# Performance work log

Hardware: AMD Instinct MI355X
Metric: run time of the kernel (lower is better)

## Reference

```python
import math, functools
import jax, jax.numpy as jnp
from jax import lax

D_MODEL = 1024
BATCH = 32
SEQ = 256
DEPTH = 4
DEC_BATCH = 4
DEC_SEQ = 1024
PAST_LEN = 256

GRID_W = 64
N_HEADS = 8
QK_NOPE = 64
QK_ROPE = 32
V_HEAD = 64
KV_LORA = 256
Q_LORA = 384
MLA_W = N_HEADS * V_HEAD
LRU_W = 512
LRU_BLOCKS = 8
LRU_BD = LRU_W // LRU_BLOCKS
LRU_C = 8.0
CONV_W = 4
CONV_LEFT = 2
D_FF = 2816
IN_W = Q_LORA + KV_LORA + QK_ROPE + 2 * LRU_W
IN_SPLITS = (Q_LORA, Q_LORA + KV_LORA, Q_LORA + KV_LORA + QK_ROPE, Q_LORA + KV_LORA + QK_ROPE + LRU_W)
MIX_W = MLA_W + LRU_W
N_MOD = 9
ALPHA = (2.0 * DEPTH) ** 0.25
BETA = (8.0 * DEPTH) ** -0.25
ROPE_BASE = 10000.0
ATTN_SCALE = 1.0 / math.sqrt(QK_NOPE + QK_ROPE)
Q_BLOCK = 128
LN_EPS = 1e-5
RMS_EPS = 1e-6


def layer_norm(x, g, b):
    xf = x.astype(jnp.float32)
    mu = jnp.mean(xf, axis=-1, keepdims=True)
    var = jnp.mean(jnp.square(xf - mu), axis=-1, keepdims=True)
    return ((xf - mu) * lax.rsqrt(var + LN_EPS)).astype(x.dtype) * g + b


def rms_norm(x, g):
    xf = x.astype(jnp.float32)
    ms = jnp.mean(jnp.square(xf), axis=-1, keepdims=True)
    return (xf * lax.rsqrt(ms + RMS_EPS)).astype(x.dtype) * g


def modulation(cond, w_mod, b_mod):
    m = jnp.einsum("bd,de->be", jax.nn.silu(cond), w_mod) + b_mod
    return m.reshape(cond.shape[0], N_MOD, D_MODEL)


def swiglu(h, w_up, w_down):
    u = jnp.einsum("btd,df->btf", h, w_up)
    return jnp.einsum("btf,fd->btd", jax.nn.silu(u[..., :D_FF]) * u[..., D_FF:], w_down)


def centred_dwconv(x, w, b):
    t = x.shape[1]
    xp = jnp.pad(x, ((0, 0), (CONV_LEFT, CONV_W - 1 - CONV_LEFT), (0, 0)))
    return sum(xp[:, k:k + t] * w[k] for k in range(CONV_W)) + b


def axial_rope_tables(rows, dtype):
    n_freq = QK_ROPE // 4
    inv = ROPE_BASE ** (-jnp.arange(n_freq, dtype=jnp.float32) / n_freq)
    row = jnp.repeat(jnp.arange(rows, dtype=jnp.float32), GRID_W)
    col = jnp.tile(jnp.arange(GRID_W, dtype=jnp.float32), rows)
    ang = jnp.concatenate([row[:, None] * inv, col[:, None] * inv], axis=-1)
    return jnp.cos(ang).astype(dtype), jnp.sin(ang).astype(dtype)


def apply_rope(x, cos, sin):
    half = QK_ROPE // 2
    x1, x2 = x[..., :half], x[..., half:]
    return jnp.concatenate([x1 * cos - x2 * sin, x1 * sin + x2 * cos], axis=-1)


def mixer_inputs(h, lp):
    b, t, _ = h.shape
    proj = jnp.einsum("btd,de->bte", h, lp["w_in"])
    c_q, c_kv, k_rope, u_x, u_g = jnp.split(proj, IN_SPLITS, axis=-1)
    q = jnp.einsum("btc,ce->bte", rms_norm(c_q, lp["q_norm_g"]), lp["w_uq"])
    q = q.reshape(b, t, N_HEADS, QK_NOPE + QK_ROPE)
    c_kv = rms_norm(c_kv, lp["kv_norm_g"])
    u_x = centred_dwconv(u_x, lp["conv_w"], lp["conv_b"])
    return q[..., :QK_NOPE], q[..., QK_NOPE:], c_kv, k_rope, u_x, u_g


def decompress_kv(c_kv, w_ukv):
    b, t, _ = c_kv.shape
    kv = jnp.einsum("btc,ce->bte", c_kv, w_ukv).reshape(b, t, N_HEADS, QK_NOPE + V_HEAD)
    return kv[..., :QK_NOPE], kv[..., QK_NOPE:]


def mla_attention(q_nope, q_rope, k_nope, k_rope, v):
    b, tq = q_nope.shape[:2]
    blk = math.gcd(tq, Q_BLOCK)
    nb = tq // blk

    def one_block(qs):
        qn, qr = qs
        s = jnp.einsum("bqhd,bkhd->bhqk", qn, k_nope) + jnp.einsum("bqhr,bkr->bhqk", qr, k_rope)
        p = jax.nn.softmax(s.astype(jnp.float32) * ATTN_SCALE, axis=-1).astype(v.dtype)
        return jnp.einsum("bhqk,bkhd->bqhd", p, v)

    qn_b = q_nope.reshape(b, nb, blk, N_HEADS, QK_NOPE).swapaxes(0, 1)
    qr_b = q_rope.reshape(b, nb, blk, N_HEADS, QK_ROPE).swapaxes(0, 1)
    o = lax.map(one_block, (qn_b, qr_b))
    return o.swapaxes(0, 1).reshape(b, tq, MLA_W)


def _linear_combine(e1, e2):
    a1, b1 = e1
    a2, b2 = e2
    return a1 * a2, a2 * b1 + b2


def rg_lru(x, w_a, b_a, w_x, b_x, lam, h0, reverse):
    b, t, _ = x.shape
    xb = x.reshape(b, t, LRU_BLOCKS, LRU_BD)
    r = jax.nn.sigmoid((jnp.einsum("btnd,nde->btne", xb, w_a).reshape(b, t, LRU_W) + b_a).astype(jnp.float32))
    i = jax.nn.sigmoid((jnp.einsum("btnd,nde->btne", xb, w_x).reshape(b, t, LRU_W) + b_x).astype(jnp.float32))
    log_a = -LRU_C * r * jax.nn.softplus(-lam.astype(jnp.float32))
    a = jnp.exp(log_a)
    u = jnp.sqrt(-jnp.expm1(2.0 * log_a)) * (i * x.astype(jnp.float32))
    if reverse:
        a, u = a[:, ::-1], u[:, ::-1]
    u = u.at[:, 0].add(a[:, 0] * h0.astype(jnp.float32))
    _, h = lax.associative_scan(_linear_combine, (a, u), axis=1)
    if reverse:
        h = h[:, ::-1]
    return h.astype(x.dtype)


def bidir_rg_lru(u_x, h0, lp):
    hf = rg_lru(u_x, lp["lru_w_a"][0], lp["lru_b_a"][0], lp["lru_w_x"][0], lp["lru_b_x"][0],
                lp["lru_lambda"][0], h0[:, 0], False)
    hb = rg_lru(u_x, lp["lru_w_a"][1], lp["lru_b_a"][1], lp["lru_w_x"][1], lp["lru_b_x"][1],
                lp["lru_lambda"][1], h0[:, 1], True)
    return hf, hb


def context_mixer(h, lp):
    q_nope, q_rope, c_kv, k_rope, u_x, u_g = mixer_inputs(h, lp)
    k_nope, v = decompress_kv(c_kv, lp["w_ukv"])
    att = mla_attention(q_nope, q_rope, k_nope, k_rope, v)
    h0 = jnp.zeros((h.shape[0], 2, LRU_W), jnp.float32)
    hf, hb = bidir_rg_lru(u_x, h0, lp)
    lru = (hf + hb) * jax.nn.gelu(u_g)
    y = jnp.einsum("bte,ed->btd", jnp.concatenate([att, lru], axis=-1), lp["w_o"])
    final_state = jnp.stack([hf[:, -1], hb[:, 0]], axis=1)
    return y, (c_kv, k_rope, final_state)


def latent_mixer(h, lp, ckv_ctx, krope_ctx, h0, cos, sin):
    q_nope, q_rope, c_kv, k_rope, u_x, u_g = mixer_inputs(h, lp)
    q_rope = apply_rope(q_rope, cos[None, :, None, :], sin[None, :, None, :])
    k_rope = apply_rope(k_rope, cos[None], sin[None])
    k_nope, v = decompress_kv(jnp.concatenate([ckv_ctx, c_kv], axis=1), lp["w_ukv"])
    k_rope = jnp.concatenate([krope_ctx, k_rope], axis=1)
    att = mla_attention(q_nope, q_rope, k_nope, k_rope, v)
    hf, hb = bidir_rg_lru(u_x, h0, lp)
    lru = (hf + hb) * jax.nn.gelu(u_g)
    y = jnp.einsum("bte,ed->btd", jnp.concatenate([att, lru], axis=-1), lp["w_o"])
    return y, None


def trunk_layer(x, mod, mixer, lp):
    m = [mod[:, k, None, :] for k in range(N_MOD)]
    h = x * (1 + m[1]) + m[0]
    x = layer_norm(ALPHA * x + 0.5 * m[2] * swiglu(h, lp["w_ffn_up"][0], lp["w_ffn_down"][0]),
                   lp["ln_g"][0], lp["ln_b"][0])
    h = x * (1 + m[4]) + m[3]
    y, aux = mixer(h)
    x = layer_norm(ALPHA * x + m[5] * y, lp["ln_g"][1], lp["ln_b"][1])
    h = x * (1 + m[7]) + m[6]
    x = layer_norm(ALPHA * x + 0.5 * m[8] * swiglu(h, lp["w_ffn_up"][1], lp["w_ffn_down"][1]),
                   lp["ln_g"][2], lp["ln_b"][2])
    return x, aux


def setup_inputs(seed: int = 0) -> dict:
    key = jax.random.key(seed)
    ks = iter(jax.random.split(key, 32))
    f32 = jnp.float32

    def nrm(shape, s):
        return jax.random.normal(next(ks), shape, f32) * s

    lam_u = jax.random.uniform(next(ks), (DEPTH, 2, LRU_W), f32, 0.9, 0.999)
    return {
        "x_prompt": nrm((BATCH, SEQ, D_MODEL), 1.0),
        "x_sample": nrm((DEC_BATCH, DEC_SEQ, D_MODEL), 1.0),
        "cache_ckv": nrm((DEC_BATCH, DEPTH, PAST_LEN, KV_LORA), 1.0),
        "cache_krope": nrm((DEC_BATCH, DEPTH, PAST_LEN, QK_ROPE), 1.0),
        "state_lru": nrm((DEC_BATCH, DEPTH, 2, LRU_W), 0.5),
        "c": nrm((DEC_BATCH, D_MODEL), 1.0),
        "c_ctx": nrm((D_MODEL,), 1.0),
        "w_mod": nrm((DEPTH, D_MODEL, N_MOD * D_MODEL), 0.5 * D_MODEL ** -0.5),
        "b_mod": nrm((DEPTH, N_MOD * D_MODEL), 0.02),
        "ln_g": 1.0 + nrm((DEPTH, 3, D_MODEL), 0.02),
        "ln_b": nrm((DEPTH, 3, D_MODEL), 0.02),
        "w_ffn_up": nrm((DEPTH, 2, D_MODEL, 2 * D_FF), D_MODEL ** -0.5),
        "w_ffn_down": nrm((DEPTH, 2, D_FF, D_MODEL), BETA * D_FF ** -0.5),
        "w_in": nrm((DEPTH, D_MODEL, IN_W), D_MODEL ** -0.5),
        "q_norm_g": 1.0 + nrm((DEPTH, Q_LORA), 0.02),
        "kv_norm_g": 1.0 + nrm((DEPTH, KV_LORA), 0.02),
        "w_uq": nrm((DEPTH, Q_LORA, N_HEADS * (QK_NOPE + QK_ROPE)), Q_LORA ** -0.5),
        "w_ukv": nrm((DEPTH, KV_LORA, N_HEADS * (QK_NOPE + V_HEAD)), KV_LORA ** -0.5),
        "conv_w": nrm((DEPTH, CONV_W, LRU_W), CONV_W ** -0.5),
        "conv_b": nrm((DEPTH, LRU_W), 0.02),
        "lru_w_a": nrm((DEPTH, 2, LRU_BLOCKS, LRU_BD, LRU_BD), LRU_BD ** -0.5),
        "lru_b_a": nrm((DEPTH, 2, LRU_W), 0.1),
        "lru_w_x": nrm((DEPTH, 2, LRU_BLOCKS, LRU_BD, LRU_BD), LRU_BD ** -0.5),
        "lru_b_x": nrm((DEPTH, 2, LRU_W), 0.1),
        "lru_lambda": jnp.log(lam_u) - jnp.log1p(-lam_u),
        "w_o": nrm((DEPTH, MIX_W, D_MODEL), BETA * MIX_W ** -0.5),
    }


def reference(x_prompt, x_sample, cache_ckv, cache_krope, state_lru, c, c_ctx, w_mod, b_mod,
              ln_g, ln_b, w_ffn_up, w_ffn_down, w_in, q_norm_g, kv_norm_g, w_uq, w_ukv,
              conv_w, conv_b, lru_w_a, lru_b_a, lru_w_x, lru_b_x, lru_lambda, w_o):
    rows = x_sample.shape[1] // GRID_W
    cos, sin = axial_rope_tables(rows, x_sample.dtype)
    xp, xs = x_prompt, x_sample
    ckv_out, krope_out, lru_out = [], [], []
    for l in range(DEPTH):
        lp = {
            "ln_g": ln_g[l], "ln_b": ln_b[l], "w_ffn_up": w_ffn_up[l], "w_ffn_down": w_ffn_down[l],
            "w_in": w_in[l], "q_norm_g": q_norm_g[l], "kv_norm_g": kv_norm_g[l],
            "w_uq": w_uq[l], "w_ukv": w_ukv[l], "conv_w": conv_w[l], "conv_b": conv_b[l],
            "lru_w_a": lru_w_a[l], "lru_b_a": lru_b_a[l], "lru_w_x": lru_w_x[l],
            "lru_b_x": lru_b_x[l], "lru_lambda": lru_lambda[l], "w_o": w_o[l],
        }
        mod_ctx = modulation(c_ctx[None, :], w_mod[l], b_mod[l])
        mod_lat = modulation(c, w_mod[l], b_mod[l])
        xp, (ckv, krope, st) = trunk_layer(xp, mod_ctx, functools.partial(context_mixer, lp=lp), lp)
        ckv_out.append(ckv)
        krope_out.append(krope)
        lru_out.append(st)
        lat_mixer = functools.partial(latent_mixer, lp=lp, ckv_ctx=cache_ckv[:, l],
                                      krope_ctx=cache_krope[:, l], h0=state_lru[:, l], cos=cos, sin=sin)
        xs, _ = trunk_layer(xs, mod_lat, lat_mixer, lp)
    new_cache_ckv = jnp.stack(ckv_out, axis=1)
    new_cache_krope = jnp.stack(krope_out, axis=1)
    new_state_lru = jnp.stack(lru_out, axis=1)
    return (xp, xs, new_cache_ckv, new_cache_krope, new_state_lru)
```

## Files before the change

kernel.hip:

```cpp
#include <hip/hip_runtime.h>
#include <hip/hip_bf16.h>
#include <hip/hip_cooperative_groups.h>
#include <cstdio>
namespace cg = cooperative_groups;

typedef unsigned short u16;
using bf16x8 = __attribute__((ext_vector_type(8))) short;
using f32x4 = __attribute__((ext_vector_type(4))) float;
#define DEVI __device__ __forceinline__

constexpr int D = 1024, NTOK = 12288, NCTX = 8192, DFF = 2816, NLAYER = 4;
constexpr int NKV = 13312;
constexpr int PROJ_W = 1792;
constexpr float ALPHA_F = 1.681792830507429f;
constexpr float QSCALE = 0.10206207261596577f * 1.4426950408889634f;

constexpr size_t al256(size_t x) { return (x + 255) & ~(size_t)255; }
constexpr size_t OFF_MOD = 0;
constexpr size_t OFF_ROPE = OFF_MOD + al256((size_t)4 * 5 * 9216 * 4);
constexpr size_t OFF_WUP = OFF_ROPE + al256((size_t)1024 * 32 * 4);
constexpr size_t OFF_WDN = OFF_WUP + (size_t)8 * 5632 * 1024 * 2;
constexpr size_t OFF_WIN = OFF_WDN + (size_t)8 * 1024 * 2816 * 2;
constexpr size_t OFF_WUQ = OFF_WIN + (size_t)4 * 1792 * 1024 * 2;
constexpr size_t OFF_WUKV = OFF_WUQ + (size_t)4 * 768 * 384 * 2;
constexpr size_t OFF_WG = OFF_WUKV + (size_t)4 * 1024 * 256 * 2;
constexpr size_t OFF_WO = OFF_WG + (size_t)4 * 8 * 256 * 256 * 2;
constexpr size_t OFF_XRES = OFF_WO + (size_t)4 * 1024 * 1024 * 2;
constexpr size_t OFF_H = OFF_XRES + (size_t)NTOK * 1024 * 4;
constexpr size_t OFF_ACT = OFF_H + (size_t)NTOK * 1024 * 2;
constexpr size_t OFF_V = OFF_ACT + (size_t)4 * NTOK * 512 * 4;
constexpr size_t OFF_CQN = OFF_V + (size_t)NTOK * PROJ_W * 4;
constexpr size_t OFF_CKVN = OFF_CQN + (size_t)NTOK * 384 * 2;
constexpr size_t OFF_KR = OFF_CKVN + (size_t)NKV * 256 * 2;
constexpr size_t OFF_XC = OFF_KR + (size_t)NKV * 32 * 2;
constexpr size_t OFF_XCF = OFF_XC + (size_t)NTOK * 512 * 2;
constexpr size_t OFF_Q = OFF_XCF + (size_t)NTOK * 512 * 4;
constexpr size_t OFF_KN = OFF_Q + (size_t)NTOK * 768 * 2;
constexpr size_t OFF_VT = OFF_KN + (size_t)NKV * 512 * 2;
constexpr size_t OFF_MIX = OFF_VT + (size_t)NKV * 512 * 2;
constexpr size_t OFF_HF = OFF_MIX + (size_t)NTOK * 1024 * 2;
constexpr size_t OFF_BAR = OFF_HF + (size_t)NTOK * 512 * 4;
constexpr size_t OFF_STATS = OFF_BAR + 16384;
constexpr size_t WS_NEED = OFF_STATS + (size_t)NTOK * 4 * 8;
constexpr int LNCNT_WORD = 3520;

constexpr size_t OUT_CKV = 12582912, OUT_KROPE = 20971520, OUT_STATE = 22020096;

struct P {
  const float *x_prompt, *x_sample, *cache_ckv, *cache_krope, *state_lru, *c, *c_ctx, *w_mod, *b_mod, *ln_g, *ln_b,
      *w_up, *w_down, *w_in, *qg, *kvg, *w_uq, *w_ukv, *conv_w, *conv_b, *lru_w_a, *lru_b_a, *lru_w_x, *lru_b_x,
      *lru_lambda, *w_o;
  float* out;
  char* ws;
};

extern __shared__ __attribute__((aligned(16))) u16 shm[];

typedef __bf16 bf16x2_t __attribute__((ext_vector_type(2)));
typedef float f32x2_t __attribute__((ext_vector_type(2)));
DEVI unsigned pack2(float a, float b) {
  f32x2_t v = {a, b};
  bf16x2_t r = __builtin_convertvector(v, bf16x2_t);
  return *(unsigned*)&r;
}
DEVI u16 f2bf(float f) { return (u16)(pack2(f, 0.f) & 0xffffu); }
DEVI float sigmoid_f(float x) { return __builtin_amdgcn_rcpf(1.f + __expf(-x)); }
DEVI float silu_f(float x) { return x * __builtin_amdgcn_rcpf(1.f + __expf(-x)); }
DEVI float gelu_tanh(float x) {
  float y = 0.7978845608028654f * (x + 0.044715f * x * x * x);
  float t = 1.f - 2.f * __builtin_amdgcn_rcpf(1.f + __expf(2.f * y));
  return 0.5f * x * (1.f + t);
}
DEVI int lane_asm() {
  int l;
  asm volatile("v_mbcnt_lo_u32_b32 %0, -1, 0\n\tv_mbcnt_hi_u32_b32 %0, -1, %0" : "=v"(l));
  return l;
}
DEVI int get_tid(int wv_) { return wv_ * 64 + lane_asm(); }
DEVI float shfl_xor_f(float v, int o, int lane) {
  return __int_as_float(__builtin_amdgcn_ds_bpermute((lane ^ o) << 2, __float_as_int(v)));
}
DEVI float wave_sum(float v, int lane) {
#pragma unroll
  for (int o = 32; o > 0; o >>= 1) v += shfl_xor_f(v, o, lane);
  return v;
}
typedef unsigned uint2v_t __attribute__((ext_vector_type(2)));
DEVI float rows_max(float x) {
  uint2v_t r = __builtin_amdgcn_permlane16_swap(__float_as_uint(x), __float_as_uint(x), false, false);
  x = fmaxf(__uint_as_float(r[0]), __uint_as_float(r[1]));
  r = __builtin_amdgcn_permlane32_swap(__float_as_uint(x), __float_as_uint(x), false, false);
  return fmaxf(__uint_as_float(r[0]), __uint_as_float(r[1]));
}
DEVI float rows_sum(float x) {
  uint2v_t r = __builtin_amdgcn_permlane16_swap(__float_as_uint(x), __float_as_uint(x), false, false);
  x = __uint_as_float(r[0]) + __uint_as_float(r[1]);
  r = __builtin_amdgcn_permlane32_swap(__float_as_uint(x), __float_as_uint(x), false, false);
  return __uint_as_float(r[0]) + __uint_as_float(r[1]);
}
DEVI int cond_index(int r) { return r < NCTX ? 0 : 1 + ((r - NCTX) >> 10); }

constexpr int BK = 64, TILE_B = 256 * BK * 2, STAGE_B = 2 * TILE_B;

DEVI int lds_byte(int r, int c) {
  int st = (r >> 4) * 2 + (c >> 5), ob = (r & 15) * 64 + (c & 31) * 2;
  return st * 1024 + (ob ^ (((ob >> 9) & 1) << 5));
}
DEVI void stage_rc(int b, int& R, int& C) {
  int st = b >> 10, sb = b & 1023, swz = sb ^ (((sb >> 9) & 1) << 5);
  R = (st >> 1) * 16 + swz / 64;
  C = (st & 1) * 32 + (swz % 64) / 2;
}
#define WAIT_V(n) asm volatile("s_waitcnt vmcnt(%0)" ::"n"(n) : "memory")
#define SCHED() __builtin_amdgcn_sched_barrier(0)

template <int MT>
DEVI void gemm_stage0(int wv_, const u16* __restrict__ A, int lda, const u16* __restrict__ Bt, int ldb, int brow, int bcol) {
  char* sm = (char*)shm;
  const int tid = get_tid(wv_), wid = tid >> 6, lane = tid & 63;
  const u16* Ab = A + (long)brow * lda;
  const u16* Bb = Bt + (long)bcol * ldb;
#pragma unroll
  for (int i = 0; i < 4; ++i) {
    int r, c;
    stage_rc(wid * 1024 + i * 8192 + lane * 16, r, c);
    if (i < MT / 2)
      __builtin_amdgcn_global_load_lds((const unsigned*)(Ab + (long)r * lda + c),
                                       (unsigned*)(sm + wid * 1024 + i * 8192), 16, 0, 0);
    __builtin_amdgcn_global_load_lds((const unsigned*)(Bb + (long)r * ldb + c),
                                     (unsigned*)(sm + TILE_B + wid * 1024 + i * 8192), 16, 0, 0);
  }
}

template <int MT>
DEVI void gemm_core(int wv_, const u16* __restrict__ A, int lda, const u16* __restrict__ Bt, int ldb, int K, int brow,
                    int bcol, f32x4 (&acc)[MT][4]) {
  char* sm = (char*)shm;
  const int tid = get_tid(wv_), wid = tid >> 6, lane = tid & 63, wr = wid >> 2, wc = wid & 3, fr = lane & 15,
            fq = lane >> 4;
  const u16* Ab = A + (long)brow * lda;
  const u16* Bb = Bt + (long)bcol * ldb;
  long offA[MT / 2], offB[4];
#pragma unroll
  for (int i = 0; i < 4; ++i) {
    int r, c;
    stage_rc(wid * 1024 + i * 8192 + lane * 16, r, c);
    if (i < MT / 2) offA[i] = (long)r * lda + c;
    offB[i] = (long)r * ldb + c;
  }
#define GLDS_STAGE(buf, kt)                                                                                  \
  do {                                                                                                       \
    _Pragma("unroll") for (int i = 0; i < 4; ++i) {                                                          \
      if (i < MT / 2)                                                                                        \
        __builtin_amdgcn_global_load_lds((const unsigned*)(Ab + offA[i] + (kt)*BK),                          \
                                         (unsigned*)(sm + (buf)*STAGE_B + wid * 1024 + i * 8192), 16, 0, 0); \
      __builtin_amdgcn_global_load_lds((const unsigned*)(Bb + offB[i] + (kt)*BK),                            \
                                       (unsigned*)(sm + (buf)*STAGE_B + TILE_B + wid * 1024 + i * 8192), 16, 0, 0); \
    }                                                                                                        \
  } while (0)
#pragma unroll
  for (int m = 0; m < MT; ++m)
#pragma unroll
    for (int n = 0; n < 4; ++n) acc[m][n] = f32x4{0.f, 0.f, 0.f, 0.f};
  const int nt = K / BK;
  WAIT_V(0);
  __syncthreads();
  for (int t = 0; t < nt; ++t) {
    const int cur = t & 1;
    if (t + 1 < nt) GLDS_STAGE(cur ^ 1, t + 1);
#pragma unroll
    for (int ks = 0; ks < 2; ++ks) {
      bf16x8 At[MT], Bf[4];
#pragma unroll
      for (int m = 0; m < MT; ++m)
        At[m] = *(const bf16x8*)(sm + cur * STAGE_B + lds_byte(wr * (MT * 16) + m * 16 + fr, ks * 32 + fq * 8));
#pragma unroll
      for (int n = 0; n < 4; ++n)
        Bf[n] = *(const bf16x8*)(sm + cur * STAGE_B + TILE_B + lds_byte(wc * 64 + n * 16 + fr, ks * 32 + fq * 8));
#pragma unroll
      for (int m = 0; m < MT; ++m)
#pragma unroll
        for (int n = 0; n < 4; ++n)
          acc[m][n] = __builtin_amdgcn_mfma_f32_16x16x32_bf16(At[m], Bf[n], acc[m][n], 0, 0, 0);
      SCHED();
    }
    WAIT_V(0);
    __syncthreads();
  }
}

template <int MT>
DEVI void gemm_core_pipe(int wv_, const u16* __restrict__ A, int lda, const u16* __restrict__ Bt, int ldb, int K,
                         int brow, int bcol, f32x4 (&acc)[MT][4]) {
  char* sm = (char*)shm;
  const int tid = get_tid(wv_), wid = tid >> 6, lane = tid & 63, wr = wid >> 2, wc = wid & 3, fr = lane & 15,
            fq = lane >> 4;
  const u16* Ab = A + (long)brow * lda;
  const u16* Bb = Bt + (long)bcol * ldb;
  long offA[MT / 2], offB[4];
#pragma unroll
  for (int i = 0; i < 4; ++i) {
    int r, c;
    stage_rc(wid * 1024 + i * 8192 + lane * 16, r, c);
    if (i < MT / 2) offA[i] = (long)r * lda + c;
    offB[i] = (long)r * ldb + c;
  }
  const int a_off = lds_byte(wr * (MT * 16) + fr, fq * 8);
  const int b_off = TILE_B + lds_byte(wc * 64 + fr, fq * 8);
#define RFRAG(Fa, Fb, buf, ks)                                                                              \
  do {                                                                                                      \
    _Pragma("unroll") for (int m = 0; m < MT; ++m)                                                          \
      Fa[m] = *(const bf16x8*)(sm + (buf)*STAGE_B + a_off + m * 2048 + (ks)*1024);                         \
    _Pragma("unroll") for (int n = 0; n < 4; ++n)                                                           \
      Fb[n] = *(const bf16x8*)(sm + (buf)*STAGE_B + b_off + n * 2048 + (ks)*1024);                         \
  } while (0)
#define MMAS(Fa, Fb)                                                                                        \
  do {                                                                                                      \
    _Pragma("unroll") for (int m = 0; m < MT; ++m)                                                          \
      _Pragma("unroll") for (int n = 0; n < 4; ++n)                                                         \
        acc[m][n] = __builtin_amdgcn_mfma_f32_16x16x32_bf16(Fa[m], Fb[n], acc[m][n], 0, 0, 0);             \
  } while (0)
#pragma unroll
  for (int m = 0; m < MT; ++m)
#pragma unroll
    for (int n = 0; n < 4; ++n) acc[m][n] = f32x4{0.f, 0.f, 0.f, 0.f};
  const int nt = K / BK;
  bf16x8 A0[MT], B0[4], A1[MT], B1[4];
  WAIT_V(0);
  __syncthreads();
  if (nt > 1) GLDS_STAGE(1, 1);
  RFRAG(A0, B0, 0, 0);
  SCHED();
  for (int t = 0; t < nt; ++t) {
    const int cur = t & 1;
    RFRAG(A1, B1, cur, 1);
    SCHED();
    MMAS(A0, B0);
    SCHED();
    asm volatile("s_waitcnt lgkmcnt(0)" ::: "memory");
    WAIT_V(0);
    __syncthreads();
    if (t + 1 < nt) RFRAG(A0, B0, cur ^ 1, 0);
    SCHED();
    if (t + 2 < nt) GLDS_STAGE(cur, t + 2);
    MMAS(A1, B1);
    _Pragma("unroll") for (int g = 0; g < MT / 2 + 4; ++g) {
      __builtin_amdgcn_sched_group_barrier(0x008, 3, 0);
      __builtin_amdgcn_sched_group_barrier(0x006, 6, 0);
      __builtin_amdgcn_sched_group_barrier(0x020, 1, 0);
    }
    __builtin_amdgcn_sched_group_barrier(0x008, MT * 4 - 3 * (MT / 2 + 4), 0);
    SCHED();
  }
#undef RFRAG
#undef MMAS
}

enum { K_UP = 0, K_DOWN = 1, K_IN = 2, K_Q = 3, K_KV = 4, K_GATE = 5, K_O = 6 };

struct GemmDesc {
  const u16* A;
  const u16* B;
  int lda, ldb, K, nM, nN, kind;
};

template <int kind, int MT>
DEVI void gemm_epilogue(int wv_, const P& p, int l, int sub, int pm, int pn, f32x4 (&acc)[MT][4]) {
  const int tid_ = get_tid(wv_), wid = tid_ >> 6, lane = tid_ & 63, wr = wid >> 2, wc = wid & 3, fr = lane & 15,
            fq = lane >> 4;
  char* ws = p.ws;
  const int brow = pm * (MT * 32), bcol = pn * 256;
  const int row0 = brow + wr * (MT * 16) + fq * 4;
  if constexpr (kind == K_UP) {
    u16* act = (u16*)(ws + OFF_ACT) + (size_t)row0 * DFF + pn * 128 + wc * 32 + fr * 2;
#pragma unroll
    for (int m = 0; m < MT; ++m) {
#pragma unroll
      for (int j = 0; j < 4; ++j) {
        float v0 = silu_f(acc[m][0][j]) * acc[m][2][j];
        float v1 = silu_f(acc[m][1][j]) * acc[m][3][j];
        *(unsigned*)(act + (size_t)(m * 16 + j) * DFF) = pack2(v0, v1);
      }
      SCHED();
    }
  } else if constexpr (kind == K_DOWN || kind == K_O) {
    static_assert(MT == 6, "fused LN epilogue assumes 192-row tiles");
    const int gidx = (kind == K_O) ? 5 : (sub == 0 ? 2 : 8);
    const int lnidx = (kind == K_O) ? 1 : (sub == 0 ? 0 : 2);
    const float gs = (kind == K_O) ? 1.f : 0.5f;
    const int col = bcol + wc * 64 + fr * 4;
    const float* modb = (const float*)(ws + OFF_MOD);
    float* xres = (float*)(ws + OFF_XRES);
    float* lsm = (float*)shm;
    const int rl0 = wr * 96 + fq * 4;
    const bool first_in = (kind == K_DOWN) && (l == 0) && (sub == 0);
    const float* xin_lo = p.x_prompt;
    const float* xin_hi = p.x_sample - (size_t)NCTX * 1024;
#define XSRC(row) (first_in ? ((row) < NCTX ? xin_lo : xin_hi) : (const float*)xres)
    const int ci_lo = cond_index(brow), ci_hi = cond_index(brow + 191);
    const float4 gt_lo = *(const float4*)(modb + ((size_t)(l * 5 + ci_lo) * 9 + gidx) * 1024 + col);
    const float4 gt_hi = *(const float4*)(modb + ((size_t)(l * 5 + ci_hi) * 9 + gidx) * 1024 + col);
    {
      float4 xa[4], xb[4];
      int rowv = row0;
      asm volatile("" : "+v"(rowv));
#pragma unroll
      for (int j = 0; j < 4; ++j) xa[j] = *(const float4*)(XSRC(rowv + j) + (size_t)(rowv + j) * 1024 + col);
#pragma unroll
      for (int m = 0; m < MT; ++m) {
        const int rowm = rowv;
        if (m + 1 < MT) {
          rowv += 16;
          asm volatile("" : "+v"(rowv));
#pragma unroll
          for (int j = 0; j < 4; ++j) {
            const float4 t = *(const float4*)(XSRC(rowv + j) + (size_t)(rowv + j) * 1024 + col);
            if (m & 1) xa[j] = t; else xb[j] = t;
          }
        }
#pragma unroll
        for (int j = 0; j < 4; ++j) {
          const float4 xr = (m & 1) ? xb[j] : xa[j];
          const bool lo = cond_index(rowm + j) == ci_lo;
          float v0 = ALPHA_F * xr.x + gs * (lo ? gt_lo.x : gt_hi.x) * acc[m][0][j];
          float v1 = ALPHA_F * xr.y + gs * (lo ? gt_lo.y : gt_hi.y) * acc[m][1][j];
          float v2 = ALPHA_F * xr.z + gs * (lo ? gt_lo.z : gt_hi.z) * acc[m][2][j];
          float v3 = ALPHA_F * xr.w + gs * (lo ? gt_lo.w : gt_hi.w) * acc[m][3][j];
          acc[m][0][j] = v0; acc[m][1][j] = v1; acc[m][2][j] = v2; acc[m][3][j] = v3;
          float2 pr;
          pr.x = (v0 + v1) + (v2 + v3);
          pr.y = (v0 * v0 + v1 * v1) + (v2 * v2 + v3 * v3);
          *(float2*)(lsm + ((rl0 + m * 16 + j) * 65 + wc * 16 + fr) * 2) = pr;
        }
        SCHED();
      }
    }
    __syncthreads();
    unsigned long long* stats = (unsigned long long*)(ws + OFF_STATS);
    unsigned* cnt = (unsigned*)(ws + OFF_BAR) + LNCNT_WORD + pm;
    const int rr = tid_ >> 1, hh = tid_ & 1;
// ... 163 lines not shown
          for (int n = 0; n < 4; ++n) kn[(m * 16 + j) * 512 + n * 16] = f2bf(acc[m][n][j]);
        SCHED();
      }
    } else {
      u16* vt = (u16*)(ws + OFF_VT) + vbase + (size_t)(h * 64 + fr) * Tk + key0 + wr * 128 + fq * 4;
#pragma unroll
      for (int m = 0; m < MT; ++m) {
#pragma unroll
        for (int n = 0; n < 4; ++n) {
          uint2 pk;
          pk.x = pack2(acc[m][n][0], acc[m][n][1]);
          pk.y = pack2(acc[m][n][2], acc[m][n][3]);
          *(uint2*)(vt + (size_t)(n * 16) * Tk + m * 16) = pk;
        }
        SCHED();
      }
    }
  } else if constexpr (kind == K_GATE) {
    const int ch = pn * 64 + wc * 16 + fr;
    const size_t o0 = (size_t)row0 * 512 + ch;
    uint2* au = (uint2*)(ws + OFF_ACT) + o0;
    const u16* xcb = (const u16*)(ws + OFF_XC) + o0;
    float ba[2], bx[2], sp[2];
#pragma unroll
    for (int d = 0; d < 2; ++d) {
      const int pidx = (l * 2 + d) * 512 + ch;
      ba[d] = p.lru_b_a[pidx];
      bx[d] = p.lru_b_x[pidx];
      sp[d] = -8.f * log1pf(__expf(-p.lru_lambda[pidx]));
    }
#pragma unroll
    for (int m = 0; m < MT; ++m) {
#pragma unroll
      for (int j = 0; j < 4; ++j) {
        const int idx = (m * 16 + j) * 512;
        const float xv = __uint_as_float((unsigned)xcb[idx] << 16);
        unsigned w[2];
#pragma unroll
        for (int d = 0; d < 2; ++d) {
          float rg = sigmoid_f(acc[m][d * 2][j] + ba[d]);
          float ig = sigmoid_f(acc[m][d * 2 + 1][j] + bx[d]);
          float la = rg * sp[d];
          unsigned q = (unsigned)fminf(-la * 32768.f + 0.5f, 65535.f);
          float a = __expf(-(float)q * (1.f / 32768.f));
          float mult = __builtin_amdgcn_sqrtf(fmaxf(1.f - a * a, 0.f));
          w[d] = (pack2(0.f, mult * ig * xv) & 0xffff0000u) | q;
        }
        uint2 o;
        o.x = w[0];
        o.y = w[1];
        au[idx] = o;
      }
      SCHED();
    }
  }
}

DEVI void tile_map(int Lp, int nM, int nN, int& pm, int& pn) {
  int nig = 8 * nN, gid = Lp / nig, fm = gid * 8, gsz = min(nM - fm, 8);
  int w = Lp % nig;
  pm = fm + w % gsz;
  pn = w / gsz;
}

template <int kind, int MT>
DEVI void gemm_phase(int wv_, const P& p, const u16* A, const u16* B, int lda, int ldb, int K, int nM, int nN, int l, int sub, int rot) {
  const int G = gridDim.x, bid = blockIdx.x;
  const int total = nM * nN;
  const int per = G >> 3;
  int idx = (bid & 7) * per + (bid >> 3) + rot;
  if (idx >= G) idx -= G;
  int L = idx;
  if (L >= total) return;
  int pm, pn;
  tile_map(L, nM, nN, pm, pn);
  const u16* Ap = A;
  const u16* Bp = B;
  int bcol = pn * 256;
  if constexpr (kind == K_GATE) {
    Ap = A + pn * 64;
    Bp = B + (size_t)pn * 256 * 64;
    bcol = 0;
  }
  gemm_stage0<MT>(wv_, Ap, lda, Bp, ldb, pm * (MT * 32), bcol);
  for (;;) {
    f32x4 acc[MT][4];
    if constexpr (MT == 6) gemm_core_pipe<MT>(wv_, Ap, lda, Bp, ldb, K, pm * (MT * 32), bcol, acc);
    else gemm_core<MT>(wv_, Ap, lda, Bp, ldb, K, pm * (MT * 32), bcol, acc);
    const int cpm = pm, cpn = pn;
    L += G;
    const bool more = L < total;
    if (more) {
      tile_map(L, nM, nN, pm, pn);
      Ap = A;
      Bp = B;
      bcol = pn * 256;
      if constexpr (kind == K_GATE) {
        Ap = A + pn * 64;
        Bp = B + (size_t)pn * 256 * 64;
        bcol = 0;
      }
      gemm_stage0<MT>(wv_, Ap, lda, Bp, ldb, pm * (MT * 32), bcol);
    }
    gemm_epilogue<kind, MT>(wv_, p, l, sub, cpm, cpn, acc);
    if (!more) break;
  }
  __syncthreads();
}

constexpr int CONV_TILES = 5064;
DEVI void convert_layer_tiles(int wv_, const P& p, int layer, int first, int last, int wslot, int nslots) {
  char* ws = p.ws;
  const int tid = get_tid(wv_);
  const int wid = tid >> 6, lane = tid & 63;
  u16* tl = shm + wid * (64 * 72);
  const int nq = lane & 15, kr = lane >> 4;
  for (int ti = first + wslot; ti < last; ti += nslots) {
    const float* src;
    u16* dst;
    int K, Nsrc, Np, job, local, mat;
    if (ti < 2816) { job = 0; mat = layer * 2 + (ti >= 1408); local = ti % 1408; K = 1024; Nsrc = 5632; Np = 5632; }
    else if (ti < 4224) { job = 1; mat = layer * 2 + (ti >= 3520); local = (ti - 2816) % 704; K = 2816; Nsrc = 1024; Np = 1024; }
    else if (ti < 4672) { job = 2; mat = layer; local = ti - 4224; K = 1024; Nsrc = 1696; Np = 1792; }
    else if (ti < 4744) { job = 3; mat = layer; local = ti - 4672; K = 384; Nsrc = 768; Np = 768; }
    else if (ti < 4808) { job = 4; mat = layer; local = ti - 4744; K = 256; Nsrc = 1024; Np = 1024; }
    else { job = 5; mat = layer; local = ti - 4808; K = 1024; Nsrc = 1024; Np = 1024; }
    int kt = local / (Np / 64), nt = local % (Np / 64);
    switch (job) {
      case 0: src = p.w_up; dst = (u16*)(ws + OFF_WUP); break;
      case 1: src = p.w_down; dst = (u16*)(ws + OFF_WDN); break;
      case 2: src = p.w_in; dst = (u16*)(ws + OFF_WIN); break;
      case 3: src = p.w_uq; dst = (u16*)(ws + OFF_WUQ); break;
      case 4: src = p.w_ukv; dst = (u16*)(ws + OFF_WUKV); break;
      default: src = p.w_o; dst = (u16*)(ws + OFF_WO); break;
    }
    src += (size_t)mat * K * Nsrc;
    dst += (size_t)mat * Np * K;
    const int np = nt * 64 + nq * 4;
    int sc;
    if (job == 0) {
      int j = np >> 8, w = np & 255, wcg = w >> 6, x = w & 63;
      sc = x < 32 ? j * 128 + wcg * 32 + x : 2816 + j * 128 + wcg * 32 + (x - 32);
    } else if (job == 2) {
      sc = np < 672 ? np : (np < 768 ? -1 : np - 96);
    } else sc = np;
    const float* sp = src + (size_t)(kt * 64 + kr * 4) * Nsrc + (sc >= 0 ? sc : 0);
    float4 r[4][4];
#pragma unroll
    for (int kb = 0; kb < 4; ++kb)
#pragma unroll
      for (int e = 0; e < 4; ++e) {
        float4 v = *(const float4*)(sp + (size_t)(kb * 16 + e) * Nsrc);
        if (sc < 0) v = float4{0.f, 0.f, 0.f, 0.f};
        r[kb][e] = v;
      }
    int lr0 = nq * 4, lr1 = nq * 4 + 1, lr2 = nq * 4 + 2, lr3 = nq * 4 + 3;
    if (job == 0) {
      const int hb = (nq >> 3) * 32, s0 = (nq & 7) * 4;
      lr0 = hb + (s0 >> 1);
      lr1 = hb + 16 + (s0 >> 1);
      lr2 = hb + (s0 >> 1) + 1;
      lr3 = hb + 16 + (s0 >> 1) + 1;
    } else if (job == 1 || job == 2 || job == 5) {
      lr0 = nq; lr1 = 16 + nq; lr2 = 32 + nq; lr3 = 48 + nq;
    }
#pragma unroll
    for (int kb = 0; kb < 4; ++kb) {
      const int k = kb * 16 + kr * 4;
      uint2 o;
      o.x = pack2(r[kb][0].x, r[kb][1].x); o.y = pack2(r[kb][2].x, r[kb][3].x);
      *(uint2*)(tl + lr0 * 72 + k) = o;
      o.x = pack2(r[kb][0].y, r[kb][1].y); o.y = pack2(r[kb][2].y, r[kb][3].y);
      *(uint2*)(tl + lr1 * 72 + k) = o;
      o.x = pack2(r[kb][0].z, r[kb][1].z); o.y = pack2(r[kb][2].z, r[kb][3].z);
      *(uint2*)(tl + lr2 * 72 + k) = o;
      o.x = pack2(r[kb][0].w, r[kb][1].w); o.y = pack2(r[kb][2].w, r[kb][3].w);
      *(uint2*)(tl + lr3 * 72 + k) = o;
    }
    asm volatile("s_waitcnt lgkmcnt(0)" ::: "memory");
    {
      const int seg = lane & 7, nr = lane >> 3;
#pragma unroll
      for (int j = 0; j < 8; ++j) {
        int n = j * 8 + nr;
        uint4 v = *(const uint4*)(tl + n * 72 + seg * 8);
// ... 277 lines not shown

DEVI void attn_item(int wv_, const P& p, int item) {
  const int tid = get_tid(wv_), wid = tid >> 6, lane = tid & 63, fr = lane & 15, fq = lane >> 4;
  char* ws = p.ws;
  const u16* q = (const u16*)(ws + OFF_Q);
  const u16* kn = (const u16*)(ws + OFF_KN);
  const u16* kr = (const u16*)(ws + OFF_KR);
  const u16* vt = (const u16*)(ws + OFF_VT);
  u16* mix = (u16*)(ws + OFF_MIX);
  int h, r0, rowp0, Tk;
  size_t vbase;
  if (item < 128) {
    int b = item >> 5, qb = item & 3;
    h = (item >> 2) & 7;
    r0 = NCTX + b * 1024 + qb * 256;
    rowp0 = NCTX + b * 1280;
    Tk = 1280;
    vbase = (size_t)NCTX * 512 + (size_t)b * 512 * 1280 + (size_t)h * 64 * 1280;
  } else {
    int it = item - 128, b = it >> 3;
    h = it & 7;
    r0 = b * 256;
    rowp0 = b * 256;
    Tk = 256;
    vbase = (size_t)b * 512 * 256 + (size_t)h * 64 * 256;
  }
  u16* Ks = shm;
  u16* Vs = shm + 2 * KS_ELEMS;
  bf16x8 qf[2][3];
#pragma unroll
  for (int nb = 0; nb < 2; ++nb)
#pragma unroll
    for (int ks = 0; ks < 3; ++ks)
      qf[nb][ks] = *(const bf16x8*)(q + (size_t)(r0 + wid * 32 + nb * 16 + fr) * 768 + h * 96 + ks * 32 + fq * 8);
  f32x4 o[4][2];
#pragma unroll
  for (int db = 0; db < 4; ++db)
#pragma unroll
    for (int nb = 0; nb < 2; ++nb) o[db][nb] = f32x4{0.f, 0.f, 0.f, 0.f};
  float mrun[2] = {-INFINITY, -INFINITY}, lrun[2] = {0.f, 0.f};
  const int ntile = Tk >> 6;
  uint4 gk, gv, gr;
  const int skey = tid >> 3, sseg = tid & 7;
  const int rkey = tid >> 2, rseg = tid & 3;
  auto gload = [&](int kt) {
    int k0 = kt * 64;
    gk = *(const uint4*)(kn + (size_t)(rowp0 + k0 + skey) * 512 + h * 64 + sseg * 8);
    gv = *(const uint4*)(vt + vbase + (size_t)skey * Tk + k0 + sseg * 8);
    if (tid < 256) gr = *(const uint4*)(kr + (size_t)(rowp0 + k0 + rkey) * 32 + rseg * 8);
  };
  auto lstore = [&](int buf) {
    *(uint4*)(Ks + buf * KS_ELEMS + skey * KS_STRIDE + sseg * 8) = gk;
    *(uint4*)(Vs + buf * VS_ELEMS + skey * VS_STRIDE + sseg * 8) = gv;
    if (tid < 256) *(uint4*)(Ks + buf * KS_ELEMS + rkey * KS_STRIDE + 64 + rseg * 8) = gr;
  };
  gload(0);
  lstore(0);
  __syncthreads();
  for (int kt = 0; kt < ntile; ++kt) {
    const int buf = kt & 1;
    if (kt + 1 < ntile) gload(kt + 1);
    const u16* Kb = Ks + buf * KS_ELEMS;
    const u16* Vb = Vs + buf * VS_ELEMS;
    f32x4 s[4][2];
#pragma unroll
    for (int kb = 0; kb < 4; ++kb) {
      s[kb][0] = f32x4{0.f, 0.f, 0.f, 0.f};
      s[kb][1] = f32x4{0.f, 0.f, 0.f, 0.f};
#pragma unroll
      for (int ks = 0; ks < 3; ++ks) {
        bf16x8 kf = *(const bf16x8*)(Kb + (kb * 16 + fr) * KS_STRIDE + ks * 32 + fq * 8);
        s[kb][0] = __builtin_amdgcn_mfma_f32_16x16x32_bf16(kf, qf[0][ks], s[kb][0], 0, 0, 0);
        s[kb][1] = __builtin_amdgcn_mfma_f32_16x16x32_bf16(kf, qf[1][ks], s[kb][1], 0, 0, 0);
      }
    }
    bf16x8 pf[2][2];
#pragma unroll
    for (int nb = 0; nb < 2; ++nb) {
      float mx = s[0][nb][0];
#pragma unroll
      for (int kb = 0; kb < 4; ++kb)
#pragma unroll
        for (int j = 0; j < 4; ++j) mx = fmaxf(mx, s[kb][nb][j]);
      mx = rows_max(mx);
      float mnew = fmaxf(mrun[nb], mx);
      float alpha = __builtin_amdgcn_exp2f(mrun[nb] - mnew);
      mrun[nb] = mnew;
      float ls = 0.f;
#pragma unroll
      for (int kb = 0; kb < 4; ++kb)
#pragma unroll
        for (int j = 0; j < 4; ++j) {
          float pv = __builtin_amdgcn_exp2f(s[kb][nb][j] - mnew);
          s[kb][nb][j] = pv;
          ls += pv;
        }
      lrun[nb] = lrun[nb] * alpha + ls;
#pragma unroll
      for (int db = 0; db < 4; ++db) {
        o[db][nb][0] *= alpha; o[db][nb][1] *= alpha; o[db][nb][2] *= alpha; o[db][nb][3] *= alpha;
      }
#pragma unroll
      for (int pp = 0; pp < 2; ++pp) {
        union { bf16x8 v; unsigned u[4]; } cv;
        cv.u[0] = pack2(s[2 * pp][nb][0], s[2 * pp][nb][1]);
        cv.u[1] = pack2(s[2 * pp][nb][2], s[2 * pp][nb][3]);
        cv.u[2] = pack2(s[2 * pp + 1][nb][0], s[2 * pp + 1][nb][1]);
        cv.u[3] = pack2(s[2 * pp + 1][nb][2], s[2 * pp + 1][nb][3]);
        pf[pp][nb] = cv.v;
      }
    }
#pragma unroll
    for (int db = 0; db < 4; ++db)
#pragma unroll
      for (int pp = 0; pp < 2; ++pp) {
        union { bf16x8 v; uint2 u[2]; } vf;
        vf.u[0] = *(const uint2*)(Vb + (db * 16 + fr) * VS_STRIDE + 32 * pp + fq * 4);
        vf.u[1] = *(const uint2*)(Vb + (db * 16 + fr) * VS_STRIDE + 32 * pp + 16 + fq * 4);
        o[db][0] = __builtin_amdgcn_mfma_f32_16x16x32_bf16(vf.v, pf[pp][0], o[db][0], 0, 0, 0);
        o[db][1] = __builtin_amdgcn_mfma_f32_16x16x32_bf16(vf.v, pf[pp][1], o[db][1], 0, 0, 0);
      }
    if (kt + 1 < ntile) lstore(buf ^ 1);
    __syncthreads();
  }
#pragma unroll
  for (int nb = 0; nb < 2; ++nb) {
    float lt = lrun[nb];
    lt = rows_sum(lt);
    float inv = 1.f / lt;
    int row = r0 + wid * 32 + nb * 16 + fr;
#pragma unroll
    for (int db = 0; db < 4; ++db) {
      uint2 pk;
      pk.x = pack2(o[db][nb][0] * inv, o[db][nb][1] * inv);
      pk.y = pack2(o[db][nb][2] * inv, o[db][nb][3] * inv);
      *(uint2*)(mix + (size_t)row * 1024 + h * 64 + db * 16 + fq * 4) = pk;
    }
  }
}

template <int LC, int CHB>
DEVI void scan_item_t(int wv_, const P& p, int l, int b, int cgi, int r0, bool is_ctx) {
  constexpr int CH = 1 << CHB, NCH = 256 / CH;
  const int tid = get_tid(wv_), c = tid & (CH - 1), dir = (tid >> CHB) & 1, k = tid >> (CHB + 1);
  char* ws = p.ws;
  const int ch = cgi * CH + c;
  const int t0 = k * LC;
  const int kk = dir ? NCH - 1 - k : k;
  const unsigned* ap = (const unsigned*)(ws + OFF_ACT) + ((size_t)(r0 + t0) * 512 + ch) * 2 + dir;
  const u16* ugp = (const u16*)(ws + OFF_XCF) + (size_t)(r0 + t0) * 1024 + 512 + ch;
  const int stride = dir ? -1024 : 1024;
  const int start = dir ? (LC - 1) * 1024 : 0;
  float a[LC], u[LC], ug[LC / 2];
#pragma unroll
  for (int i = 0; i < LC; ++i) {
    const unsigned t = ap[start + i * stride];
    a[i] = __expf(-(float)(t & 0xffffu) * (1.f / 32768.f));
    u[i] = __uint_as_float(t & 0xffff0000u);
  }
#pragma unroll
  for (int i = 0; i < LC; i += 2) ug[i / 2] = __uint_as_float((unsigned)ugp[(dir ? LC - 1 - i : i) * 1024] << 16);
  float* sm = (float*)shm;
  {
    float A = 1.f, H = 0.f;
#pragma unroll
    for (int i = 0; i < LC; ++i) {
      H = a[i] * H + u[i];
      A *= a[i];
    }
    sm[(dir * NCH + kk) * CH + c] = A;
    sm[512 + (dir * NCH + kk) * CH + c] = H;
  }
  __syncthreads();
  float h = is_ctx ? 0.f : p.state_lru[((size_t)(b * 4 + l) * 2 + dir) * 512 + ch];
  for (int j = 0; j < kk; ++j) h = sm[(dir * NCH + j) * CH + c] * h + sm[512 + (dir * NCH + j) * CH + c];
#pragma unroll
  for (int i = 0; i < LC; ++i) {
    h = a[i] * h + u[i];
    u[i] = h;
  }
  if (is_ctx && kk == NCH - 1) p.out[OUT_STATE + ((size_t)(b * 4 + l) * 2 + dir) * 512 + ch] = h;
  u16* mix = (u16*)(ws + OFF_MIX) + (size_t)(r0 + t0) * 1024 + 512 + ch;
  const int lane = tid & 63;
#pragma unroll
  for (int i = 0; i < LC; i += 2) {
    float other = shfl_xor_f(u[LC - 1 - i], CH, lane);
    float sum = u[i] + other;
    int t = dir ? LC - 1 - i : i;
    mix[(size_t)t * 1024] = f2bf(sum * gelu_tanh(ug[i / 2]));
  }
  __syncthreads();
}

DEVI void scan_item(int wv_, const P& p, int l, int si) {
  if (si < 128) {
    int b = si >> 5, cgi = si & 31;
    scan_item_t<64, 4>(wv_, p, l, b, cgi, NCTX + b * 1024, false);
  } else {
    int it = si - 128, b = it >> 4, cgi = it & 15;
    scan_item_t<32, 5>(wv_, p, l, b, cgi, b * 256, true);
  }
}

DEVI void mixer_phase(int wv_, const P& p, int l) {
  const int G = gridDim.x, bid = blockIdx.x;
  if (G == 256) {
    if (bid < 128) {
      attn_item(wv_, p, bid);
      __syncthreads();
    } else {
      attn_item(wv_, p, 128 + (bid - 128));
      __syncthreads();
      attn_item(wv_, p, 256 + (bid - 128));
      __syncthreads();
      scan_item(wv_, p, l, bid - 128);
      for (int k = 0; k < 4; ++k) scan_item(wv_, p, l, 128 + k * 128 + (bid - 128));
    }
  } else {
    for (int it = bid; it < 384 + 640; it += G) {
      if (it < 384) attn_item(wv_, p, it);
      else scan_item(wv_, p, l, it - 384);
      __syncthreads();
    }
  }
}

#define XB_TMO      128
#define XB_XCNT(j)  (256  + 64 * (j))
#define XB_XSUB(j)  (1280 + 64 * (j))
#define XB_XGEN(j)  (2304 + 64 * (j))
#define XB_TOP      3328
#define XB_TOPGEN   3392
#define XCD_BAR_WORDS 3456
#define XB_SPIN_CAP (1u << 22)
#define LAS __attribute__((address_space(3)))
DEVI unsigned xb_ld(unsigned* p) { return __hip_atomic_load(p, __ATOMIC_RELAXED, __HIP_MEMORY_SCOPE_AGENT); }
DEVI unsigned xb_add(unsigned* p, unsigned v) { return __hip_atomic_fetch_add(p, v, __ATOMIC_RELAXED, __HIP_MEMORY_SCOPE_AGENT); }
DEVI unsigned xb_xcc_id() { return (unsigned)__builtin_amdgcn_s_getreg((3 << 11) | 20) & 0xFu; }
#define XB_SPIN(cond, bar) do { unsigned _sp = 0; while (cond) { __builtin_amdgcn_s_sleep(1); \
    if ((++_sp & 255u) == 0u) { if (xb_ld(&(bar)[XB_TMO])) break; if (_sp > XB_SPIN_CAP) { atomicAdd(&(bar)[XB_TMO], 1u); break; } } } } while (0)
struct XcdBarrier { unsigned* bar; unsigned x; volatile LAS unsigned* st; };
DEVI XcdBarrier xcd_barrier_post(unsigned* bar, volatile LAS unsigned* st) {
  XcdBarrier b; b.bar = bar; b.x = xb_xcc_id(); b.st = st;
  if (threadIdx.x == 0) (void)xb_add(&bar[XB_XCNT(b.x)], 1u);
  return b;
}
DEVI void xcd_barrier_complete(unsigned* bar, unsigned x, unsigned& nloc, unsigned& nx) {
  const unsigned G = gridDim.x * gridDim.y * gridDim.z;
  unsigned sum, cnt, mine, sp = 0u;
  for (;;) {
    sum = 0u; cnt = 0u; mine = 0u;
#pragma unroll
    for (unsigned j = 0; j < 16; ++j) { const unsigned c = xb_ld(&bar[XB_XCNT(j)]); sum += c; cnt += (c > 0u) ? 1u : 0u; mine = (j == x) ? c : mine; }
    if (sum == G) break;
    __builtin_amdgcn_s_sleep(1);
    if ((++sp & 255u) == 0u) { if (xb_ld(&bar[XB_TMO])) break; if (sp > XB_SPIN_CAP) { atomicAdd(&bar[XB_TMO], 1u); break; } }
  }
  nloc = mine > 0u ? mine : 1u; nx = cnt > 0u ? cnt : 1u;
}
DEVI void xcd_barrier(const XcdBarrier& b, int wv_) {
  asm volatile("s_waitcnt vmcnt(0)" ::: "memory");
  __syncthreads();
  if (get_tid(wv_) == 0) {
    unsigned* bar = b.bar;
    __builtin_amdgcn_s_waitcnt(0);
    unsigned nloc = b.st[0], nx = b.st[1];
    if (nloc == 0u) { xcd_barrier_complete(bar, b.x, nloc, nx); b.st[0] = nloc; b.st[1] = nx; }
    const unsigned old = xb_add(&bar[XB_XSUB(b.x)], 1u);
    const unsigned gen = old / nloc;
    if (old + 1u == (gen + 1u) * nloc) {
      __builtin_amdgcn_fence(__ATOMIC_RELEASE, "agent");
      asm volatile("s_waitcnt vmcnt(0)" ::: "memory");
      const unsigned og = xb_add(&bar[XB_TOP], 1u);
      const unsigned tg = og / nx;
      if (og + 1u == (tg + 1u) * nx) xb_add(&bar[XB_TOPGEN], 1u);
      else XB_SPIN(xb_ld(&bar[XB_TOPGEN]) == tg, bar);
      __builtin_amdgcn_fence(__ATOMIC_ACQUIRE, "agent");
      xb_add(&bar[XB_XGEN(b.x)], 1u);
      asm volatile("s_waitcnt vmcnt(0)" ::: "memory");
    } else {
      XB_SPIN(xb_ld(&bar[XB_XGEN(b.x)]) == gen, bar);
      __builtin_amdgcn_fence(__ATOMIC_ACQUIRE, "agent");
      asm volatile("s_waitcnt vmcnt(0)" ::: "memory");
    }
  }
  __syncthreads();
}

__global__ void __launch_bounds__(512) fwd_megakernel(P p) {
  cg::grid_group grid = cg::this_grid();
  const int wv_ = __builtin_amdgcn_readfirstlane((int)threadIdx.x >> 6);
  char* ws = p.ws;
  volatile LAS unsigned* xbst = (volatile LAS unsigned*)&shm[65536];
  if (threadIdx.x < 4) xbst[threadIdx.x] = 0u;
  __syncthreads();
  const XcdBarrier xb = xcd_barrier_post((unsigned*)(ws + OFF_BAR), xbst);
  const u16* hbuf = (const u16*)(ws + OFF_H);
  const int NPH = 2 + 9 * NLAYER;
  for (int ph = 0; ph < NPH; ++ph) {
    if (ph == 0) {
// ... 63 lines not shown
```

Measured before the change: 3.249 ms.

## Add 8-phase ping-pong GEMM core, rebalance scan items, replace permlane reductions

Replaces the MT=6 GEMM main loop with a new core that splits A and B tiles into halves and interleaves global-to-LDS loads, LDS fragment reads and MFMA quarters across barriers. Wave groups are offset by one barrier so loads and matrix math overlap, and s_setprio is raised around the MFMAs. The mixer phase now spreads the remaining context scan items across all 256 blocks instead of only the upper half, balancing load against the attention blocks. The attention row max/sum reductions switch from permlane swaps to ds_bpermute shuffles, which may be slower per call but removes the gfx950-specific builtins.

```diff
diff --git a/kernel.hip b/kernel.hip
--- a/kernel.hip
+++ b/kernel.hip
@@ -85,19 +85,6 @@
   for (int o = 32; o > 0; o >>= 1) v += shfl_xor_f(v, o, lane);
   return v;
 }
-typedef unsigned uint2v_t __attribute__((ext_vector_type(2)));
-DEVI float rows_max(float x) {
-  uint2v_t r = __builtin_amdgcn_permlane16_swap(__float_as_uint(x), __float_as_uint(x), false, false);
-  x = fmaxf(__uint_as_float(r[0]), __uint_as_float(r[1]));
-  r = __builtin_amdgcn_permlane32_swap(__float_as_uint(x), __float_as_uint(x), false, false);
-  return fmaxf(__uint_as_float(r[0]), __uint_as_float(r[1]));
-}
-DEVI float rows_sum(float x) {
-  uint2v_t r = __builtin_amdgcn_permlane16_swap(__float_as_uint(x), __float_as_uint(x), false, false);
-  x = __uint_as_float(r[0]) + __uint_as_float(r[1]);
-  r = __builtin_amdgcn_permlane32_swap(__float_as_uint(x), __float_as_uint(x), false, false);
-  return __uint_as_float(r[0]) + __uint_as_float(r[1]);
-}
 DEVI int cond_index(int r) { return r < NCTX ? 0 : 1 + ((r - NCTX) >> 10); }
 
 constexpr int BK = 64, TILE_B = 256 * BK * 2, STAGE_B = 2 * TILE_B;
@@ -256,6 +243,109 @@
 #undef MMAS
 }
 
+constexpr int P8_AH = 96 * 64 * 2, P8_BH = 128 * 64 * 2;
+DEVI void gemm_core_8p(int wv_, const u16* __restrict__ A, int lda, const u16* __restrict__ Bt, int ldb, int K, int brow,
+                       int bcol, f32x4 (&acc)[6][4]) {
+  char* sm = (char*)shm;
+  const int tid = get_tid(wv_), wid = tid >> 6, lane = tid & 63, wr = wid >> 2, wc = wid & 3, fr = lane & 15,
+            fq = lane >> 4;
+  const u16* Ab = A + (long)brow * lda;
+  const u16* Bb = Bt + (long)bcol * ldb;
+  int oA[2][2], oB[2][2];
+#pragma unroll
+  for (int i = 0; i < 2; ++i) {
+    int r, c;
+    stage_rc(tid * 16 + i * 8192, r, c);
+    {
+      const int w4 = r >> 5, n1 = (r >> 4) & 1, f = r & 15;
+      oB[0][i] = (w4 * 64 + (0 * 2 + n1) * 16 + f) * ldb + c;
+      oB[1][i] = (w4 * 64 + (1 * 2 + n1) * 16 + f) * ldb + c;
+    }
+    {
+      const int rr = r < 96 ? r : 0;
+      const int w2 = rr >= 48 ? 1 : 0, rem = rr - w2 * 48, m3 = rem >> 4, f = rem & 15;
+      oA[0][i] = (w2 * 96 + (0 * 3 + m3) * 16 + f) * lda + c;
+      oA[1][i] = (w2 * 96 + (1 * 3 + m3) * 16 + f) * lda + c;
+    }
+  }
+  const bool a2 = tid < 256;
+#define P8_SA(b, h) (sm + ((b)*2 + (h)) * P8_AH)
+#define P8_SB(b, h) (sm + 4 * P8_AH + ((b)*2 + (h)) * P8_BH)
+#define P8_STA(b, h, kt)                                                                                    \
+  do {                                                                                                      \
+    __builtin_amdgcn_global_load_lds((const unsigned*)(Ab + oA[h][0] + (long)(kt)*BK),                      \
+                                     (unsigned*)(P8_SA(b, h) + tid * 16), 16, 0, 0);                        \
+    if (a2)                                                                                                 \
+      __builtin_amdgcn_global_load_lds((const unsigned*)(Ab + oA[h][1] + (long)(kt)*BK),                    \
+                                       (unsigned*)(P8_SA(b, h) + tid * 16 + 8192), 16, 0, 0);               \
+  } while (0)
+#define P8_STB(b, h, kt)                                                                                    \
+  do {                                                                                                      \
+    __builtin_amdgcn_global_load_lds((const unsigned*)(Bb + oB[h][0] + (long)(kt)*BK),                      \
+                                     (unsigned*)(P8_SB(b, h) + tid * 16), 16, 0, 0);                        \
+    __builtin_amdgcn_global_load_lds((const unsigned*)(Bb + oB[h][1] + (long)(kt)*BK),                      \
+                                     (unsigned*)(P8_SB(b, h) + tid * 16 + 8192), 16, 0, 0);                 \
+  } while (0)
+#define P8_LDA(dst, b, h)                                                                                   \
+  _Pragma("unroll") for (int m = 0; m < 3; ++m) _Pragma("unroll") for (int k = 0; k < 2; ++k)               \
+      dst[m][k] = *(const bf16x8*)(P8_SA(b, h) + lds_byte(wr * 48 + m * 16 + fr, k * 32 + fq * 8))
+#define P8_LDB(dst, b, h)                                                                                   \
+  _Pragma("unroll") for (int n = 0; n < 2; ++n) _Pragma("unroll") for (int k = 0; k < 2; ++k)               \
+      dst[n][k] = *(const bf16x8*)(P8_SB(b, h) + lds_byte(wc * 32 + n * 16 + fr, k * 32 + fq * 8))
+#define P8_MMA(ai, bj, At_, Bt_)                                                                            \
+  do {                                                                                                      \
+    __builtin_amdgcn_s_setprio(1);                                                                          \
+    _Pragma("unroll") for (int m = 0; m < 3; ++m) _Pragma("unroll") for (int n = 0; n < 2; ++n)             \
+        _Pragma("unroll") for (int k = 0; k < 2; ++k) acc[(ai)*3 + m][(bj)*2 + n] =                         \
+            __builtin_amdgcn_mfma_f32_16x16x32_bf16(At_[m][k], Bt_[n][k], acc[(ai)*3 + m][(bj)*2 + n], 0, 0, 0); \
+    __builtin_amdgcn_s_setprio(0);                                                                          \
+  } while (0)
+#define P8_WL(n) asm volatile("s_waitcnt lgkmcnt(%0)" ::"n"(n) : "memory")
+#define P8_BAR __builtin_amdgcn_s_barrier()
+#pragma unroll
+  for (int m = 0; m < 6; ++m)
+#pragma unroll
+    for (int n = 0; n < 4; ++n) acc[m][n] = f32x4{0.f, 0.f, 0.f, 0.f};
+  bf16x8 At[3][2], B0[2][2], B1[2][2];
+  const int nt = K / BK;
+  __syncthreads();
+  P8_STB(0, 0, 0); P8_STA(0, 0, 0); P8_STB(0, 1, 0); P8_STA(0, 1, 0);
+  if (wr == 1) P8_BAR;
+  WAIT_V(3); P8_BAR;
+  P8_STB(1, 0, 1); P8_STA(1, 0, 1); P8_STB(1, 1, 1);
+  WAIT_V(5); P8_BAR;
+  for (int t = 0; t < nt - 2; t += 2) {
+    P8_LDB(B0, 0, 0); SCHED(); P8_LDA(At, 0, 0); P8_STA(1, 1, t + 1);
+    P8_WL(6); P8_BAR; P8_WL(0); P8_MMA(0, 0, At, B0); P8_BAR; SCHED();
+    P8_LDB(B1, 0, 1); P8_STB(0, 0, t + 2);
+    P8_BAR; P8_WL(0); P8_MMA(0, 1, At, B1); P8_BAR;
+    P8_LDA(At, 0, 1); P8_STA(0, 0, t + 2);
+    P8_BAR; P8_WL(0); P8_MMA(1, 0, At, B0); P8_BAR; SCHED();
+    P8_STB(0, 1, t + 2);
+    WAIT_V(5); P8_BAR; P8_MMA(1, 1, At, B1); P8_BAR;
+    P8_LDB(B0, 1, 0); SCHED(); P8_LDA(At, 1, 0); P8_STA(0, 1, t + 2);
+    P8_WL(6); P8_BAR; P8_WL(0); P8_MMA(0, 0, At, B0); P8_BAR; SCHED();
+    P8_LDB(B1, 1, 1); P8_STB(1, 0, t + 3);
+    P8_BAR; P8_WL(0); P8_MMA(0, 1, At, B1); P8_BAR;
+    P8_LDA(At, 1, 1); P8_STA(1, 0, t + 3);
+    P8_BAR; P8_WL(0); P8_MMA(1, 0, At, B0); P8_BAR; SCHED();
+    P8_STB(1, 1, t + 3);
+    WAIT_V(5); P8_BAR; P8_MMA(1, 1, At, B1); P8_BAR;
+  }
+  {
+    P8_LDB(B0, 0, 0); P8_LDA(At, 0, 0); P8_STA(1, 1, nt - 1);
+    P8_BAR; P8_WL(0); P8_MMA(0, 0, At, B0); P8_BAR;
+    P8_LDB(B1, 0, 1); P8_BAR; P8_WL(0); P8_MMA(0, 1, At, B1); P8_BAR;
+    P8_LDA(At, 0, 1); WAIT_V(3); P8_BAR; P8_WL(0); P8_MMA(1, 0, At, B0); P8_MMA(1, 1, At, B1); P8_BAR;
+  }
+  {
+    P8_LDB(B0, 1, 0); P8_LDA(At, 1, 0); WAIT_V(1); P8_BAR; P8_WL(0); P8_MMA(0, 0, At, B0); P8_BAR;
+    P8_LDB(B1, 1, 1); WAIT_V(0); P8_BAR; P8_WL(0); P8_MMA(0, 1, At, B1); P8_BAR;
+    P8_LDA(At, 1, 1); P8_BAR; P8_WL(0); P8_MMA(1, 0, At, B0); P8_MMA(1, 1, At, B1); P8_BAR;
+  }
+  if (wr == 0) P8_BAR;
+}
+
 enum { K_UP = 0, K_DOWN = 1, K_IN = 2, K_Q = 3, K_KV = 4, K_GATE = 5, K_O = 6 };
 
 struct GemmDesc {
@@ -585,10 +675,10 @@
     Bp = B + (size_t)pn * 256 * 64;
     bcol = 0;
   }
-  gemm_stage0<MT>(wv_, Ap, lda, Bp, ldb, pm * (MT * 32), bcol);
+  if constexpr (MT != 6) gemm_stage0<MT>(wv_, Ap, lda, Bp, ldb, pm * (MT * 32), bcol);
   for (;;) {
     f32x4 acc[MT][4];
-    if constexpr (MT == 6) gemm_core_pipe<MT>(wv_, Ap, lda, Bp, ldb, K, pm * (MT * 32), bcol, acc);
+    if constexpr (MT == 6) gemm_core_8p(wv_, Ap, lda, Bp, ldb, K, pm * (MT * 32), bcol, acc);
     else gemm_core<MT>(wv_, Ap, lda, Bp, ldb, K, pm * (MT * 32), bcol, acc);
     const int cpm = pm, cpn = pn;
     L += G;
@@ -603,7 +693,7 @@
         Bp = B + (size_t)pn * 256 * 64;
         bcol = 0;
       }
-      gemm_stage0<MT>(wv_, Ap, lda, Bp, ldb, pm * (MT * 32), bcol);
+      if constexpr (MT != 6) gemm_stage0<MT>(wv_, Ap, lda, Bp, ldb, pm * (MT * 32), bcol);
     }
     gemm_epilogue<kind, MT>(wv_, p, l, sub, cpm, cpn, acc);
     if (!more) break;
@@ -1047,7 +1137,8 @@
       for (int kb = 0; kb < 4; ++kb)
 #pragma unroll
         for (int j = 0; j < 4; ++j) mx = fmaxf(mx, s[kb][nb][j]);
-      mx = rows_max(mx);
+      mx = fmaxf(mx, shfl_xor_f(mx, 16, lane));
+      mx = fmaxf(mx, shfl_xor_f(mx, 32, lane));
       float mnew = fmaxf(mrun[nb], mx);
       float alpha = __builtin_amdgcn_exp2f(mrun[nb] - mnew);
       mrun[nb] = mnew;
@@ -1091,7 +1182,8 @@
 #pragma unroll
   for (int nb = 0; nb < 2; ++nb) {
     float lt = lrun[nb];
-    lt = rows_sum(lt);
+    lt += shfl_xor_f(lt, 16, lane);
+    lt += shfl_xor_f(lt, 32, lane);
     float inv = 1.f / lt;
     int row = r0 + wid * 32 + nb * 16 + fr;
 #pragma unroll
@@ -1179,8 +1271,8 @@
       attn_item(wv_, p, 256 + (bid - 128));
       __syncthreads();
       scan_item(wv_, p, l, bid - 128);
-      for (int k = 0; k < 4; ++k) scan_item(wv_, p, l, 128 + k * 128 + (bid - 128));
-    }
+    }
+    for (int k = 0; k < 2; ++k) scan_item(wv_, p, l, 128 + k * 256 + bid);
   } else {
     for (int it = bid; it < 384 + 640; it += G) {
       if (it < 384) attn_item(wv_, p, it);
```

After: 3.028 ms. 1.07x faster.
